# Kernel optimization log

Hardware: AMD Instinct MI355X
Metric: run time of the kernel (lower is better)

Reference implementation:

```python
"""Hybrid decoder block: parallel MoBA block-sparse attention + GLA linear attention,
merged by per-channel sigmoid gates (Griffin-style), followed by a SwiGLU FFN, with
sandwich RMSNorm (Gemma-2 style) around both sub-layers.

Inputs : x (BATCH, SEQ, D_MODEL) float32, plus per-layer parameters stacked on a
         leading DEPTH axis.
Output : (BATCH, SEQ, D_MODEL)
"""
import jax, jax.numpy as jnp
from jax import lax
import numpy as np

D_MODEL = 4096
BATCH = 4
SEQ = 2048
DEPTH = 1

EPS = 1e-6
MOBA_HEAD_DIM = 128
MOBA_HEADS = D_MODEL // 256
MOBA_WIDTH = MOBA_HEADS * MOBA_HEAD_DIM
MOBA_BLOCK = 256
MOBA_TOPK = 3
MOBA_QCHUNK = 16
ROPE_THETA = 10000.0
GLA_HEADS = D_MODEL // 512
GLA_K_WIDTH = D_MODEL // 2
GLA_V_WIDTH = D_MODEL
GLA_DK = GLA_K_WIDTH // GLA_HEADS
GLA_DV = GLA_V_WIDTH // GLA_HEADS
GLA_GATE_RANK = 16
GLA_GATE_TAU = 16.0
GLA_CHUNK = 64
D_FF = -(-8 * D_MODEL // (3 * 256)) * 256
IN_SPLITS = (MOBA_WIDTH, MOBA_WIDTH, MOBA_WIDTH,
             GLA_K_WIDTH, GLA_K_WIDTH, GLA_V_WIDTH,
             GLA_V_WIDTH, GLA_GATE_RANK,
             D_MODEL, D_MODEL)
IN_COLS = sum(IN_SPLITS)


def _rmsnorm(x, g):
    xf = x.astype(jnp.float32)
    y = xf * lax.rsqrt(jnp.mean(xf * xf, axis=-1, keepdims=True) + EPS)
    return (y * g.astype(jnp.float32)).astype(x.dtype)


def _split_cols(u, sizes):
    idx = [int(v) for v in np.cumsum(sizes)[:-1]]
    return jnp.split(u, idx, axis=-1)


def _rope(x, pos):
    d = x.shape[-1]
    half = d // 2
    inv_freq = ROPE_THETA ** (-jnp.arange(half, dtype=jnp.float32) / half)
    ang = pos.astype(jnp.float32)[:, None] * inv_freq[None, :]
    cos = jnp.cos(ang)[None, :, None, :]
    sin = jnp.sin(ang)[None, :, None, :]
    xf = x.astype(jnp.float32)
    x1, x2 = xf[..., :half], xf[..., half:]
    out = jnp.concatenate([x1 * cos - x2 * sin, x2 * cos + x1 * sin], axis=-1)
    return out.astype(x.dtype)


def _moba_attention(q, k, v):
    """MoBA: q, k, v (B, S, H, D) -> (B, S, H*D).
    Each query scores every fully-past key block by q . mean(k_block), keeps the
    top min(TOPK, #past blocks), gathers those blocks' keys/values and attends to
    them jointly with its own block (causal inside it)."""
    B, S, H, D = q.shape
    s_pad = -(-S // MOBA_BLOCK) * MOBA_BLOCK
    pad = ((0, 0), (0, s_pad - S), (0, 0), (0, 0))
    q, k, v = [jnp.pad(t, pad).transpose(0, 2, 1, 3) for t in (q, k, v)]
    nb = s_pad // MOBA_BLOCK
    scale = D ** -0.5
    kb = k.reshape(B, H, nb, MOBA_BLOCK, D)
    vb = v.reshape(B, H, nb, MOBA_BLOCK, D)

    kmean = jnp.mean(kb.astype(jnp.float32), axis=3)
    gate = jnp.einsum('bhsd,bhnd->bhsn', q.astype(jnp.float32), kmean)
    q_blk = jnp.arange(s_pad) // MOBA_BLOCK
    past = jnp.arange(nb)[None, :] < q_blk[:, None]
    gate = jnp.where(past[None, None], gate, -jnp.inf)
    k_sel = min(MOBA_TOPK, nb)
    top_val, top_idx = lax.top_k(gate, k_sel)
    top_ok = jnp.isfinite(top_val)

    n_chunks = s_pad // MOBA_QCHUNK
    qc = q.reshape(B, H, n_chunks, MOBA_QCHUNK, D).transpose(2, 0, 1, 3, 4)
    idx_c = top_idx.reshape(B, H, n_chunks, MOBA_QCHUNK, k_sel).transpose(2, 0, 1, 3, 4)
    ok_c = top_ok.reshape(B, H, n_chunks, MOBA_QCHUNK, k_sel).transpose(2, 0, 1, 3, 4)
    b_ix = jnp.arange(B)[:, None, None, None]
    h_ix = jnp.arange(H)[None, :, None, None]

    def chunk(args):
        c, qi, ii, oki = args
        q0 = c * MOBA_QCHUNK
        own = q0 // MOBA_BLOCK
        k_g = kb[b_ix, h_ix, ii]
        v_g = vb[b_ix, h_ix, ii]
        s_sel = jnp.einsum('bhqd,bhqtkd->bhqtk', qi, k_g).astype(jnp.float32) * scale
        s_sel = jnp.where(oki[..., None], s_sel, -jnp.inf)
        s_sel = s_sel.reshape(B, H, MOBA_QCHUNK, k_sel * MOBA_BLOCK)
        k_own = lax.dynamic_index_in_dim(kb, own, axis=2, keepdims=False)
        v_own = lax.dynamic_index_in_dim(vb, own, axis=2, keepdims=False)
        s_own = jnp.einsum('bhqd,bhkd->bhqk', qi, k_own).astype(jnp.float32) * scale
        qpos = q0 + jnp.arange(MOBA_QCHUNK)
        kpos = own * MOBA_BLOCK + jnp.arange(MOBA_BLOCK)
        s_own = jnp.where((kpos[None, :] <= qpos[:, None])[None, None], s_own, -jnp.inf)
        p = jax.nn.softmax(jnp.concatenate([s_sel, s_own], axis=-1), axis=-1).astype(v.dtype)
        p_sel = p[..., :k_sel * MOBA_BLOCK].reshape(B, H, MOBA_QCHUNK, k_sel, MOBA_BLOCK)
        p_own = p[..., k_sel * MOBA_BLOCK:]
        return (jnp.einsum('bhqtk,bhqtkd->bhqd', p_sel, v_g)
                + jnp.einsum('bhqk,bhkd->bhqd', p_own, v_own))

    o = lax.map(chunk, (jnp.arange(n_chunks), qc, idx_c, ok_c))
    o = o.transpose(1, 0, 3, 2, 4).reshape(B, s_pad, H * D)
    return o[:, :S]


def _gla(q, k, v, log_a):
    """Chunked gated linear attention.
    q, k, log_a: (B, S, H, DK); v: (B, S, H, DV) -> (B, S, H, DV) float32.
    S_t = diag(a_t) S_{t-1} + k_t^T v_t ;  o_t = q_t S_t (q scaled by DK^-0.5)."""
    B, S, H, DK = q.shape
    DV = v.shape[-1]
    nc = S // GLA_CHUNK

    def chunked(t):
        return t.astype(jnp.float32).reshape(B, nc, GLA_CHUNK, H, t.shape[-1]).transpose(1, 0, 3, 2, 4)

    qc = chunked(q) * (DK ** -0.5)
    kc = chunked(k)
    vc = chunked(v)
    bcum = jnp.cumsum(chunked(log_a), axis=3)
    b_last = bcum[:, :, :, -1:, :]
    q_dec = qc * jnp.exp(bcum)
    k_inv = kc * jnp.exp(-bcum)
    k_to_end = kc * jnp.exp(b_last - bcum)
    causal = jnp.tril(jnp.ones((GLA_CHUNK, GLA_CHUNK), dtype=bool))
    attn = jnp.einsum('nbhid,nbhjd->nbhij', q_dec, k_inv)
    attn = jnp.where(causal, attn, 0.0)
    o_intra = jnp.einsum('nbhij,nbhjv->nbhiv', attn, vc)

    def step(state, inp):
        q_d, k_e, v_c, dl = inp
        o = jnp.einsum('bhid,bhdv->bhiv', q_d, state)
        state = jnp.exp(dl)[:, :, 0, :, None] * state + jnp.einsum('bhjd,bhjv->bhdv', k_e, v_c)
        return state, o

    s0 = jnp.zeros((B, H, DK, DV), jnp.float32)
    _, o_inter = lax.scan(step, s0, (q_dec, k_to_end, vc, b_last))
    o = o_intra + o_inter
    return o.transpose(1, 0, 3, 2, 4).reshape(B, S, H, DV)


def _mixer(h, w_in, gla_gate_up, gla_gate_bias, gla_out_norm_g,
           w_branch_moba, w_branch_gla, w_out):
    B, S, _ = h.shape
    u = h @ w_in
    mq, mk, mv, gq, gk, gv, gr, ga_down, g_moba, g_gla = _split_cols(u, IN_SPLITS)
    pos = jnp.arange(S)
    mq = _rope(mq.reshape(B, S, MOBA_HEADS, MOBA_HEAD_DIM), pos)
    mk = _rope(mk.reshape(B, S, MOBA_HEADS, MOBA_HEAD_DIM), pos)
    mv = mv.reshape(B, S, MOBA_HEADS, MOBA_HEAD_DIM)
    y_moba = _moba_attention(mq, mk, mv) @ w_branch_moba
    log_a = jax.nn.log_sigmoid((ga_down @ gla_gate_up + gla_gate_bias).astype(jnp.float32)) / GLA_GATE_TAU
    o = _gla(gq.reshape(B, S, GLA_HEADS, GLA_DK),
             gk.reshape(B, S, GLA_HEADS, GLA_DK),
             gv.reshape(B, S, GLA_HEADS, GLA_DV),
             log_a.reshape(B, S, GLA_HEADS, GLA_DK)).astype(h.dtype)
    o = _rmsnorm(o, gla_out_norm_g).reshape(B, S, GLA_V_WIDTH) * jax.nn.silu(gr)
    y_gla = o @ w_branch_gla
    merged = jax.nn.sigmoid(g_moba) * y_moba + jax.nn.sigmoid(g_gla) * y_gla
    return merged @ w_out


def _swiglu(h, w_gate, w_up, w_down):
    return (jax.nn.silu(h @ w_gate) * (h @ w_up)) @ w_down


def setup_inputs(seed: int = 0) -> dict:
    key = jax.random.key(seed)
    ks = jax.random.split(key, 16)
    f32 = jnp.float32

    def dense(k, fan_in, fan_out):
        return jax.random.normal(k, (DEPTH, fan_in, fan_out), f32) * fan_in ** -0.5

    def gain(k, n):
        return 1.0 + 0.02 * jax.random.normal(k, (DEPTH, n), f32)

    return {
        "x": jax.random.normal(ks[0], (BATCH, SEQ, D_MODEL), f32),
        "pre_mix_norm_g": gain(ks[1], D_MODEL),
        "w_in": dense(ks[2], D_MODEL, IN_COLS),
        "gla_gate_up": dense(ks[3], GLA_GATE_RANK, GLA_K_WIDTH),
        "gla_gate_bias": 0.1 * jax.random.normal(ks[4], (DEPTH, GLA_K_WIDTH), f32),
        "gla_out_norm_g": gain(ks[5], GLA_DV),
        "w_branch_moba": dense(ks[6], MOBA_WIDTH, D_MODEL),
        "w_branch_gla": dense(ks[7], GLA_V_WIDTH, D_MODEL),
        "w_out": dense(ks[8], D_MODEL, D_MODEL),
        "post_mix_norm_g": gain(ks[9], D_MODEL),
        "pre_ffn_norm_g": gain(ks[10], D_MODEL),
        "w_ffn_gate": dense(ks[11], D_MODEL, D_FF),
        "w_ffn_up": dense(ks[12], D_MODEL, D_FF),
        "w_ffn_down": dense(ks[13], D_FF, D_MODEL),
        "post_ffn_norm_g": gain(ks[14], D_MODEL),
    }


def reference(x, pre_mix_norm_g, w_in, gla_gate_up, gla_gate_bias, gla_out_norm_g,
              w_branch_moba, w_branch_gla, w_out, post_mix_norm_g, pre_ffn_norm_g,
              w_ffn_gate, w_ffn_up, w_ffn_down, post_ffn_norm_g):
    for layer in range(DEPTH):
        h = _rmsnorm(x, pre_mix_norm_g[layer])
        y = _mixer(h, w_in[layer], gla_gate_up[layer], gla_gate_bias[layer],
                   gla_out_norm_g[layer], w_branch_moba[layer], w_branch_gla[layer],
                   w_out[layer])
        x = x + _rmsnorm(y, post_mix_norm_g[layer])
        h = _rmsnorm(x, pre_ffn_norm_g[layer])
        y = _swiglu(h, w_ffn_gate[layer], w_ffn_up[layer], w_ffn_down[layer])
        x = x + _rmsnorm(y, post_ffn_norm_g[layer])
    return x
```

## Files before the change

### kernel.hip

```cpp
#include <hip/hip_runtime.h>
#include <cstdio>
#include <cstdint>
#include <cstring>
namespace pg8 {
#define PG8_LAS __attribute__((address_space(3)))
typedef unsigned short bf16_t;
typedef short bf16x8 __attribute__((ext_vector_type(8)));
typedef float f32x4 __attribute__((ext_vector_type(4)));
typedef unsigned u32x4 __attribute__((ext_vector_type(4)));
constexpr int BM = 256, BK = 64, HALF = 128, HTB = HALF * BK * 2  , STAGE_BYTES = 8 * HTB, NXCD = 8, WGM = 8;

__host__ __device__ __forceinline__ int lds_byte(int r, int c) { const int st = (r >> 4) * 2 + (c >> 5), rr = r & 15, cc = c & 31, ob = rr * 64 + cc * 2; return st * 1024 + (ob ^ (((ob >> 9) & 1) << 5)); }
__host__ __device__ __forceinline__ void stage_rc(int b, int& R, int& C) { const int st = b / 1024, sb = b % 1024, swz = sb ^ (((sb >> 9) & 1) << 5); R = (st >> 1) * 16 + swz / 64; C = (st & 1) * 32 + (swz % 64) / 2; }
__host__ __device__ __forceinline__ int perm32(int rho) { const int n = rho >> 4, i = rho & 15; return 8 * (i >> 2) + 4 * n + (i & 3); }

struct Unit { int pm, pn; };
struct Gemm { const bf16_t* A; const bf16_t* Bt; int M, N, K; };

struct StaticOrder {
    int nM, nN, nwg, G, c;
    __host__ __device__ void init(int M, int N, int G_, int c_) { nM = M / BM; nN = N / BM; nwg = nM * nN; G = G_; c = c_; }
    __host__ __device__ bool next(int i, Unit& u) const {
        const long L = (long)i * G + c; if (L >= nwg) return false;
        int wgid = (int)L; { const int q = nwg / NXCD, r = nwg % NXCD, xcd = wgid % NXCD, off = wgid / NXCD; wgid = (xcd < r ? xcd * (q + 1) : r * (q + 1) + (xcd - r) * q) + off; }
// ... 117 lines not shown
        if constexpr (ALIGN_EPI) { if (wr == 0) PG8_BAR; }
        if constexpr (!Epi::AFTER_DRAIN) { E(acc, cur, wr, wc, fr, fq); S.done(cur); }
        if (!has_next) break;
#pragma unroll
        for (int a = 0; a < 2; ++a)
#pragma unroll
            for (int b = 0; b < 2; ++b)
#pragma unroll
                for (int m = 0; m < 4; ++m)
#pragma unroll
                    for (int n = 0; n < 2; ++n) acc[a][b][m][n] = (f32x4){0.f, 0.f, 0.f, 0.f};
        cur = nxt; cA = nA; cB = nB; ++ui;
        if constexpr (ALIGN_EPI) { if (wr == 1) PG8_BAR; }
    }
    PG8_WAIT_V(0);
    if constexpr (!ALIGN_EPI) { if (wr == 0) PG8_BAR; }
    PG8_BAR;
    if constexpr (Epi::AFTER_DRAIN) { E.fused(acc, cur, wr, wc, fr, fq, lds, wid, lane); S.done(cur); }
#undef PG8_SA
#undef PG8_SB
#undef PG8_STAGE
#undef PG8_LDA
#undef PG8_LDB
#undef PG8_MMA
#undef PG8_WAIT_V
#undef PG8_WAIT_L
#undef PG8_BAR
#undef PG8_SCHED
}
}

namespace pg8 {
struct EpiBf16Plain {
    static constexpr bool PERM = true, AFTER_DRAIN = false;
    bf16_t* O; int ldc;
    __device__ __forceinline__ void operator()(const f32x4 (&acc)[2][2][4][2], const Unit& u, int wr, int wc, int fr, int fq) const {
        const int row0 = u.pm * BM + wr * 64 + fr; const int col0 = u.pn * BM + wc * 32 + 8 * fq;
#pragma unroll
        for (int ai = 0; ai < 2; ++ai)
#pragma unroll
            for (int m = 0; m < 4; ++m) { bf16_t* rowp = O + (size_t)(row0 + ai * HALF + m * 16) * ldc + col0;
#pragma unroll
                for (int bj = 0; bj < 2; ++bj) { const f32x4 v0 = acc[ai][bj][m][0], v1 = acc[ai][bj][m][1];
                    u32x4 w; w.x = cvt_pk_bf16(v0[0], v0[1]); w.y = cvt_pk_bf16(v0[2], v0[3]); w.z = cvt_pk_bf16(v1[0], v1[1]); w.w = cvt_pk_bf16(v1[2], v1[3]);
                    *(u32x4*)(rowp + bj * HALF) = w; } }
    }
};
}

namespace pg8 {
__device__ __forceinline__ float sigm(float x) { return __builtin_amdgcn_rcpf(1.f + __expf(-x)); }
struct EpiSwiGLU {
    static constexpr bool PERM = true, AFTER_DRAIN = false;
    bf16_t* O; int ldc; const float* rs;
    __device__ __forceinline__ void operator()(const f32x4 (&acc)[2][2][4][2], const Unit& u, int wr, int wc, int fr, int fq) const {
        const int row0 = u.pm * BM + wr * 64 + fr; const int col0 = u.pn * HALF + wc * 32 + 8 * fq;
#pragma unroll
        for (int ai = 0; ai < 2; ++ai)
#pragma unroll
            for (int m = 0; m < 4; ++m) { bf16_t* rowp = O + (size_t)(row0 + ai * HALF + m * 16) * ldc + col0; float v[8]; const float r = rs[row0 + ai * HALF + m * 16];
#pragma unroll
                for (int n = 0; n < 2; ++n)
#pragma unroll
                    for (int e = 0; e < 4; ++e) { const float g = acc[ai][0][m][n][e] * r, up = acc[ai][1][m][n][e] * r; v[4 * n + e] = g * sigm(g) * up; }
                u32x4 w; w.x = cvt_pk_bf16(v[0], v[1]); w.y = cvt_pk_bf16(v[2], v[3]); w.z = cvt_pk_bf16(v[4], v[5]); w.w = cvt_pk_bf16(v[6], v[7]);
                *(u32x4*)rowp = w; }
    }
};
struct EpiGateF32 {
    static constexpr bool PERM = true, AFTER_DRAIN = false;
    bf16_t* Y; int ldc; const bf16_t* G; int ldg;
    __device__ __forceinline__ void operator()(const f32x4 (&acc)[2][2][4][2], const Unit& u, int wr, int wc, int fr, int fq) const {
        const int row0 = u.pm * BM + wr * 64 + fr; const int col0 = u.pn * BM + wc * 32 + 8 * fq;
#pragma unroll
        for (int ai = 0; ai < 2; ++ai)
#pragma unroll
            for (int m = 0; m < 4; ++m) { const size_t r = (size_t)(row0 + ai * HALF + m * 16);
#pragma unroll
                for (int bj = 0; bj < 2; ++bj) { const u32x4 g = *(const u32x4*)(G + r * ldg + col0 + bj * HALF); f32x4 o0, o1;
#pragma unroll
                    for (int e = 0; e < 2; ++e) { o0[2 * e] = sigm(__uint_as_float(g[e] << 16)) * acc[ai][bj][m][0][2 * e]; o0[2 * e + 1] = sigm(__uint_as_float(g[e] & 0xffff0000u)) * acc[ai][bj][m][0][2 * e + 1];
                        o1[2 * e] = sigm(__uint_as_float(g[2 + e] << 16)) * acc[ai][bj][m][1][2 * e]; o1[2 * e + 1] = sigm(__uint_as_float(g[2 + e] & 0xffff0000u)) * acc[ai][bj][m][1][2 * e + 1]; }
                    u32x4 w; w.x = cvt_pk_bf16(o0[0], o0[1]); w.y = cvt_pk_bf16(o0[2], o0[3]); w.z = cvt_pk_bf16(o1[0], o1[1]); w.w = cvt_pk_bf16(o1[2], o1[3]);
                    *(u32x4*)(Y + r * ldc + col0 + bj * HALF) = w; } }
    }
};
struct EpiMergeBf16 {
    static constexpr bool PERM = true, AFTER_DRAIN = false;
    bf16_t* O; int ldc; const bf16_t* Y; const bf16_t* G; int ldg;
    __device__ __forceinline__ void operator()(const f32x4 (&acc)[2][2][4][2], const Unit& u, int wr, int wc, int fr, int fq) const {
        const int row0 = u.pm * BM + wr * 64 + fr; const int col0 = u.pn * BM + wc * 32 + 8 * fq;
#pragma unroll
        for (int ai = 0; ai < 2; ++ai)
#pragma unroll
            for (int m = 0; m < 4; ++m) { const size_t r = (size_t)(row0 + ai * HALF + m * 16);
#pragma unroll
                for (int bj = 0; bj < 2; ++bj) { const u32x4 g = *(const u32x4*)(G + r * ldg + col0 + bj * HALF); const u32x4 yw = *(const u32x4*)(Y + r * ldc + col0 + bj * HALF); const f32x4 y0 = {__uint_as_float(yw[0] << 16), __uint_as_float(yw[0] & 0xffff0000u), __uint_as_float(yw[1] << 16), __uint_as_float(yw[1] & 0xffff0000u)}, y1 = {__uint_as_float(yw[2] << 16), __uint_as_float(yw[2] & 0xffff0000u), __uint_as_float(yw[3] << 16), __uint_as_float(yw[3] & 0xffff0000u)}; f32x4 o0, o1;
#pragma unroll
                    for (int e = 0; e < 2; ++e) { o0[2 * e] = y0[2 * e] + sigm(__uint_as_float(g[e] << 16)) * acc[ai][bj][m][0][2 * e]; o0[2 * e + 1] = y0[2 * e + 1] + sigm(__uint_as_float(g[e] & 0xffff0000u)) * acc[ai][bj][m][0][2 * e + 1];
                        o1[2 * e] = y1[2 * e] + sigm(__uint_as_float(g[2 + e] << 16)) * acc[ai][bj][m][1][2 * e]; o1[2 * e + 1] = y1[2 * e + 1] + sigm(__uint_as_float(g[2 + e] & 0xffff0000u)) * acc[ai][bj][m][1][2 * e + 1]; }
                    u32x4 w; w.x = cvt_pk_bf16(o0[0], o0[1]); w.y = cvt_pk_bf16(o0[2], o0[3]); w.z = cvt_pk_bf16(o1[0], o1[1]); w.w = cvt_pk_bf16(o1[2], o1[3]);
                    *(u32x4*)(O + r * ldc + col0 + bj * HALF) = w; } }
    }
};
}

namespace pg8 {
struct EpiIn {
    static constexpr bool PERM = true, AFTER_DRAIN = false;
    bf16_t* O; int ldc; const float* CS; const float* SN; float* KS;
    __device__ __forceinline__ void operator()(const f32x4 (&acc)[2][2][4][2], const Unit& u, int wr, int wc, int fr_, int fq_) const {
        int fr = fr_, fq = fq_; asm volatile("" : "+v"(fr), "+v"(fq));
        const int row0 = u.pm * BM + wr * 64 + fr; const int col0 = u.pn * BM + wc * 32 + 8 * fq;
        if (u.pn >= 16) {
#pragma unroll
            for (int ai = 0; ai < 2; ++ai)
#pragma unroll
// ... 425 lines not shown
#undef GF_SUPD
#undef GF_TR4
#pragma unroll
        for (int it = 0; it < 4; ++it) { const f32x4 o = oa[it]; float sq = (o[0] * o[0] + o[1] * o[1]) + (o[2] * o[2] + o[3] * o[3]);
            *(GF_LAS float*)(lds + L_SSX + (16 * it + l15) * PSX + (4 * w + g) * 4) = sq;
            float m0 = __uint_as_float(sg[it].x << 16), m1 = __uint_as_float(sg[it].x & 0xffff0000u), m2 = __uint_as_float(sg[it].y << 16), m3 = __uint_as_float(sg[it].y & 0xffff0000u);
            m0 = m0 * __builtin_amdgcn_rcpf(1.f + __expf(-m0)); m1 = m1 * __builtin_amdgcn_rcpf(1.f + __expf(-m1)); m2 = m2 * __builtin_amdgcn_rcpf(1.f + __expf(-m2)); m3 = m3 * __builtin_amdgcn_rcpf(1.f + __expf(-m3));
            u32x2 ov; ov.x = cvtpk(o[0] * g4[0] * m0, o[1] * g4[1] * m1); ov.y = cvtpk(o[2] * g4[2] * m2, o[3] * g4[3] * m3);
            ovp[it] = ov; }
        asm volatile("s_waitcnt lgkmcnt(0)" ::: "memory"); __syncthreads();
        { float ws[8];
#pragma unroll
            for (int k = 0; k < 8; ++k) { const f32x4 a = *(const GF_LAS f32x4*)(lds + L_SSX + (8 * w + (lane & 7)) * PSX + 16 * k); ws[k] = (a[0] + a[1]) + (a[2] + a[3]); }
            ssp = ((ws[0] + ws[1]) + (ws[2] + ws[3])) + ((ws[4] + ws[5]) + (ws[6] + ws[7])); }
    }
    GF_PUBLISH(31); GF_RSTD(30);
    asm volatile("s_waitcnt lgkmcnt(0)" ::: "memory"); __syncthreads();
    GF_FINAL(30);
#pragma unroll
    for (int it = 0; it < 4; ++it) ovq[it] = ovp[it];
    ssq = ssp; pv = -1.f;
    __syncthreads();
    GF_RSTD(31);
    asm volatile("s_waitcnt lgkmcnt(0)" ::: "memory"); __syncthreads();
    GF_FINAL(31);
    __syncthreads();
#undef GF_RSTD
#undef GF_PUBLISH
#undef GF_PEEK
#undef GF_FINAL
#undef GF_LOAD
#undef GF_LOAD_Q
#undef GF_LOAD_K
#undef GF_LOAD_V
}
#undef GF_FRAG
}

constexpr int D_MODEL = 4096, BATCH = 4, SEQ = 2048, MTOK = BATCH * SEQ;
constexpr int IN_COLS = 26640, IN_PAD = 26624;
constexpr int OFF_MQ = 0, OFF_MK = 2048, OFF_MV = 4096, OFF_GQ = 6144, OFF_GK = 8192, OFF_GV = 10240, OFF_GR = 14336, OFF_SM = 18432, OFF_SG = 22528, GA_SRC = 18432  , GA_ROW = 26624  ;
constexpr int D_FF = 11008;
constexpr float EPS = 1e-6f;
constexpr int NWAVES = 8, NTHR = 512;
constexpr int WD_SPLIT = 256;
constexpr int LDS_BYTES = 147456, MISC_OFF = 131072;

struct Params {
    const float* in[15]; float* out; unsigned char* ws; unsigned* ctl;
    int ph_lo, ph_hi;
};
struct Ctx { int tid, lane, wave, G, bid; LAS unsigned char* lds; };

constexpr int CV_GK_OFF = 8 * 8448;
__device__ __forceinline__ void conv_stage_gain(const Ctx& c, const float* __restrict__ g, int K) { __syncthreads(); for (int i = c.tid; i < K; i += NTHR) *(LAS float*)(c.lds + CV_GK_OFF + 4 * i) = g[i]; __syncthreads(); }
template <int MODE, int KG = 8, bool KSC = false> __device__ __forceinline__ void conv_items(const Ctx& c, const float* __restrict__ W, int K, int N, bf16_t* __restrict__ Bt, int row_off, int u_begin = 0, int u_end = 0x7fffffff) {
    LAS unsigned* scr = (LAS unsigned*)(c.lds + c.wave * 8448);
    typedef float f4v_ __attribute__((ext_vector_type(4)));
    const int lane = c.lane, cq = lane & 15, r = lane >> 4; constexpr int NG = 8 / KG; const int nblk = (N + 63) / 64, nbg = (nblk + NG - 1) / NG, nunits_all = nbg * (K / (64 * KG)), nunits = nunits_all < u_end ? nunits_all : u_end;
#define CV_COORD(U_) const int kb_ = ((U_) / nbg) * KG + (c.wave % KG), nb_ = ((U_) % nbg) * NG + (c.wave / KG); const int k0 = kb_ * 64, n0 = nb_ * 64; const bool live = ((U_) < nunits) && (nb_ < nblk); const bool ok = (n0 + 4 * cq) < N;
  \

#define CV_LOAD(v_, U_) do { const int Uc_ = ((U_) < nunits) ? (U_) : nunits - 1; int kb_ = (Uc_ / nbg) * KG + (c.wave % KG), nb_ = (Uc_ % nbg) * NG + (c.wave / KG); nb_ = nb_ < nblk ? nb_ : nblk - 1; \
        const int k0 = kb_ * 64, n0 = nb_ * 64; const bool ok = (n0 + 4 * cq) < N; const int nc_ = ok ? (n0 + 4 * cq) : (N - 4); \
        _Pragma("unroll") for (int i = 0; i < 16; ++i) { const int kk = 8 * (i >> 1) + 2 * r + (i & 1); f4v_ t_ = __builtin_nontemporal_load((const f4v_*)(W + (size_t)(k0 + kk) * N + nc_)); \
            if (!ok) t_ = (f4v_){0.f, 0.f, 0.f, 0.f}; v_[i] = t_; } } while (0)
#define CV_PROC(v_, U_) do { CV_COORD(U_) (void)ok; if (live) { \
        _Pragma("unroll") for (int m = 0; m < 8; ++m) { const int kp = 4 * m + r;         \
            float ga_ = 1.f, gb_ = 1.f; if (KSC) { typedef float f2g_ __attribute__((ext_vector_type(2))); const f2g_ gg_ = *(const LAS f2g_*)(c.lds + CV_GK_OFF + 4 * (k0 + 2 * kp)); ga_ = gg_[0]; gb_ = gg_[1]; } \
            scr[(4 * cq + 0) * 33 + kp] = pk2(v_[2 * m][0] * ga_, v_[2 * m + 1][0] * gb_); scr[(4 * cq + 1) * 33 + kp] = pk2(v_[2 * m][1] * ga_, v_[2 * m + 1][1] * gb_); \
            scr[(4 * cq + 2) * 33 + kp] = pk2(v_[2 * m][2] * ga_, v_[2 * m + 1][2] * gb_); scr[(4 * cq + 3) * 33 + kp] = pk2(v_[2 * m][3] * ga_, v_[2 * m + 1][3] * gb_); } \
        LDS_WAIT(); asm volatile("" ::: "memory"); \
        _Pragma("unroll") for (int ps = 0; ps < 4; ++ps) { const int nn = (lane >> 2) + 16 * ps, q = lane & 3; const LAS unsigned* sp = scr + nn * 33 + 8 * q; \
            uint4 o0, o1; o0.x = sp[0]; o0.y = sp[1]; o0.z = sp[2]; o0.w = sp[3]; o1.x = sp[4]; o1.y = sp[5]; o1.z = sp[6]; o1.w = sp[7]; \
            const int n = n0 + nn; const int drow = (MODE == 0) ? (row_off + n) : (MODE == 1) ? ((n >> 7) * 256 + (n & 127) + row_off) : ((n < 4096) ? ((n & ~127) + 8 * ((n & 63) >> 2) + 4 * ((n >> 6) & 1) + (n & 3)) : (n < GA_SRC) ? n : (n < GA_SRC + 16) ? (GA_ROW + n - GA_SRC) : (n - 16)) + row_off; \
            if (n < N) { uint4* dp = (uint4*)(Bt + (size_t)drow * K + k0 + 16 * q); dp[0] = o0; dp[1] = o1; } } \
        LDS_WAIT(); asm volatile("" ::: "memory"); } } while (0)
    f4v_ va[16], vb[16];
    CV_LOAD(va, u_begin + c.bid);
    for (int U = u_begin + c.bid; U < nunits; U += 2 * c.G) {
        CV_LOAD(vb, U + c.G);
        CV_PROC(va, U);
        CV_LOAD(va, U + 2 * c.G);
        CV_PROC(vb, U + c.G);
    }
#undef CV_COORD
#undef CV_LOAD
#undef CV_PROC
}
__device__ __forceinline__ void rmsnorm_rows_bf16(const Ctx& c, const float* __restrict__ x, const float* __restrict__ g, bf16_t* __restrict__ out) {
    typedef float f4v_ __attribute__((ext_vector_type(4)));
    const int lane = c.lane, stride = c.G * NWAVES; const float4* gr = (const float4*)g + lane;
#define RN_LOAD(v_, row_) do { if ((row_) < MTOK) { const f4v_* xr = (const f4v_*)(x + (size_t)(row_) * D_MODEL) + lane; _Pragma("unroll") for (int j = 0; j < 16; ++j) v_[j] = xr[64 * j]; } } while (0)
#define RN_PROC(v_, row_) do { if ((row_) < MTOK) { float s = 0.f; \
        _Pragma("unroll") for (int j = 0; j < 16; ++j) s += v_[j][0] * v_[j][0] + v_[j][1] * v_[j][1] + v_[j][2] * v_[j][2] + v_[j][3] * v_[j][3]; \
        const float rstd = rsqrtf(wave_sum(s) * (1.f / D_MODEL) + EPS); uint2* o = (uint2*)(out + (size_t)(row_) * D_MODEL) + lane; \
        _Pragma("unroll") for (int j = 0; j < 16; ++j) { const float4 gg = gr[64 * j]; uint2 w; w.x = pk2(v_[j][0] * rstd * gg.x, v_[j][1] * rstd * gg.y); w.y = pk2(v_[j][2] * rstd * gg.z, v_[j][3] * rstd * gg.w); o[64 * j] = w; \
            if ((j & 3) == 3) asm volatile("" ::: "memory"); } } } while (0)
    f4v_ va[16], vb[16];
    const int row0 = c.bid * NWAVES + c.wave; RN_LOAD(va, row0);
    for (int row = row0; row < MTOK; row += 2 * stride) { RN_LOAD(vb, row + stride); RN_PROC(va, row); RN_LOAD(va, row + 2 * stride); RN_PROC(vb, row + stride); }
#undef RN_LOAD
#undef RN_PROC
}
__device__ __forceinline__ void rope_table_phase(const Ctx& c, float* __restrict__ CS, float* __restrict__ SN) {
    for (int i = c.bid * NTHR + c.tid; i < SEQ * 64; i += c.G * NTHR) { const int j = i & 63, pos = i >> 6;
        const float inv_freq = powf(10000.f, -(float)j / 64.f); const float ang = (float)pos * inv_freq; CS[i] = cosf(ang); SN[i] = sinf(ang); }
}
__device__ __forceinline__ void gla_prep_phase(const Ctx& c, const bf16_t* __restrict__ u, const bf16_t* __restrict__ hrows, const bf16_t* __restrict__ wga, const float* __restrict__ up, const float* __restrict__ bias, float* __restrict__ DEC,
                                               bf16_t* __restrict__ Qd, bf16_t* __restrict__ Ki) {
    LAS float* ga = (LAS float*)c.lds; LAS float* gap = ga + 1024;
    for (int item = c.bid; item < (MTOK / 64) * 2; item += c.G) { const int ci = item >> 1, col = (item & 1) * 1024 + 2 * c.tid;
        __syncthreads();
        unsigned qc[16], kc[16], qn[16], kn[16];
#define PREP_LOAD(q_, k_, tb_) do { _Pragma("unroll") for (int i = 0; i < 16; ++i) { const size_t row_ = (size_t)ci * 64 + (tb_) + i; q_[i] = *(const unsigned*)(u + row_ * IN_PAD + OFF_GQ + col); k_[i] = *(const unsigned*)(u + row_ * IN_PAD + OFF_GK + col); } } while (0)
        PREP_LOAD(qc, kc, 0);
        {
            const int mt = c.wave & 3, kh = c.wave >> 2, l15 = c.lane & 15, lq = c.lane >> 4; pg8::f32x4 a4 = {0.f, 0.f, 0.f, 0.f};
            const bf16_t* hp = hrows + (size_t)(ci * 64 + 16 * mt + l15) * 4096 + 2048 * kh + 8 * lq; const bf16_t* wp = wga + (size_t)l15 * 4096 + 2048 * kh + 8 * lq;
#pragma unroll 16
            for (int ks = 0; ks < 64; ++ks) { const pg8::bf16x8 hf = *(const pg8::bf16x8*)(hp + 32 * ks), wf = *(const pg8::bf16x8*)(wp + 32 * ks); a4 = __builtin_amdgcn_mfma_f32_16x16x32_bf16(hf, wf, a4, 0, 0, 0); }
#pragma unroll
            for (int r = 0; r < 4; ++r) gap[kh * 1024 + (16 * mt + 4 * lq + r) * 16 + l15] = a4[r];
            asm volatile("s_waitcnt lgkmcnt(0)" ::: "memory"); __syncthreads();
            ga[c.tid] = gap[c.tid] + gap[1024 + c.tid]; ga[512 + c.tid] = gap[512 + c.tid] + gap[1536 + c.tid]; }
        float up0[16], up1[16];
#pragma unroll
        for (int r = 0; r < 16; ++r) { const float2 v = *(const float2*)(up + r * 2048 + col); up0[r] = v.x; up1[r] = v.y; }
        const float2 bs = *(const float2*)(bias + col);
        asm volatile("s_waitcnt lgkmcnt(0)" ::: "memory"); __syncthreads();
        float bl0 = 0.f, bl1 = 0.f;
        for (int t = 0; t < 64; ++t) { float x0 = bs.x, x1 = bs.y;
#pragma unroll
            for (int r = 0; r < 16; ++r) { const float g = ga[t * 16 + r]; x0 += g * up0[r]; x1 += g * up1[r]; }
            bl0 += (fminf(x0, 0.f) - __logf(1.f + __expf(-fabsf(x0)))) * 0.0625f; bl1 += (fminf(x1, 0.f) - __logf(1.f + __expf(-fabsf(x1)))) * 0.0625f; }
        *(float2*)(DEC + (size_t)ci * 2048 + col) = make_float2(__expf(bl0), __expf(bl1));
        float bc0 = 0.f, bc1 = 0.f;
#pragma unroll 1
        for (int tb = 0; tb < 64; tb += 16) {
            if (tb + 16 < 64) PREP_LOAD(qn, kn, tb + 16);
            asm volatile("" ::: "memory");
#pragma unroll
          for (int i = 0; i < 16; ++i) { const int t = tb + i; float x0 = bs.x, x1 = bs.y; const size_t row = (size_t)ci * 64 + t;
            const unsigned qw = qc[i], kw = kc[i];
#pragma unroll
            for (int r = 0; r < 16; ++r) { const float g = ga[t * 16 + r]; x0 += g * up0[r]; x1 += g * up1[r]; }
            bc0 += (fminf(x0, 0.f) - __logf(1.f + __expf(-fabsf(x0)))) * 0.0625f; bc1 += (fminf(x1, 0.f) - __logf(1.f + __expf(-fabsf(x1)))) * 0.0625f;
            const float q0 = __uint_as_float(qw << 16), q1 = __uint_as_float(qw & 0xffff0000u), k0 = __uint_as_float(kw << 16), k1 = __uint_as_float(kw & 0xffff0000u);
            const float e0 = __expf(bc0), e1 = __expf(bc1);
            *(unsigned*)(Qd + row * 2048 + col) = pk2(q0 * 0.0625f * e0, q1 * 0.0625f * e1);
            *(unsigned*)(Ki + row * 2048 + col) = pk2(k0 * __expf(-bc0), k1 * __expf(-bc1)); }
            asm volatile("" ::: "memory");
#pragma unroll
            for (int i = 0; i < 16; ++i) { qc[i] = qn[i]; kc[i] = kn[i]; }
        }
#undef PREP_LOAD
    }
    __syncthreads();
}
__device__ __forceinline__ void resnorm1_phase(const Ctx& c, const float* __restrict__ x, const bf16_t* y, const float* __restrict__ g1, const float* __restrict__ g2, float* __restrict__ rstd1, bf16_t* __restrict__ h2, bf16_t* x1b) {
    const int lane = c.lane;
    for (int row = c.bid * NWAVES + c.wave; row < MTOK; row += c.G * NWAVES) {
        const uint2* yr = (const uint2*)(y + (size_t)row * D_MODEL) + lane; uint2* x1o = (uint2*)(x1b + (size_t)row * D_MODEL) + lane; const float4* xr = (const float4*)(x + (size_t)row * D_MODEL) + lane;
        uint2 yw[16]; float4 v[16]; float s = 0.f;
#pragma unroll
        for (int j = 0; j < 16; ++j) yw[j] = yr[64 * j];
#pragma unroll
        for (int j = 0; j < 16; ++j) v[j] = xr[64 * j];
        asm volatile("" ::: "memory");
#pragma unroll
        for (int j = 0; j < 16; ++j) { const float a = __uint_as_float(yw[j].x << 16), b = __uint_as_float(yw[j].x & 0xffff0000u), cc = __uint_as_float(yw[j].y << 16), d = __uint_as_float(yw[j].y & 0xffff0000u); s += a * a + b * b + cc * cc + d * d; }
        const float rstd = rsqrtf(wave_sum(s) * (1.f / D_MODEL) + EPS); float s2 = 0.f;
#pragma unroll
        for (int j = 0; j < 16; ++j) asm volatile("" : "+v"(yw[j].x), "+v"(yw[j].y));
#pragma unroll
        for (int j = 0; j < 16; ++j) { const float4 gg = ((const float4*)g1)[lane + 64 * j];
            v[j].x = v[j].x + __uint_as_float(yw[j].x << 16) * rstd * gg.x; v[j].y = v[j].y + __uint_as_float(yw[j].x & 0xffff0000u) * rstd * gg.y;
            v[j].z = v[j].z + __uint_as_float(yw[j].y << 16) * rstd * gg.z; v[j].w = v[j].w + __uint_as_float(yw[j].y & 0xffff0000u) * rstd * gg.w;
            s2 += v[j].x * v[j].x + v[j].y * v[j].y + v[j].z * v[j].z + v[j].w * v[j].w;
            { uint2 w1; w1.x = pk2(v[j].x, v[j].y); w1.y = pk2(v[j].z, v[j].w); x1o[64 * j] = w1; }
            if ((j & 3) == 3) asm volatile("" ::: "memory"); }
        const float rstd2 = rsqrtf(wave_sum(s2) * (1.f / D_MODEL) + EPS);
        if (lane == 0) rstd1[row] = rstd2;
    }
}
__device__ __forceinline__ void resnorm2_phase(const Ctx& c, const bf16_t* __restrict__ x1b, const bf16_t* __restrict__ y2, const float* __restrict__ g2, float* __restrict__ out) {
    const int lane = c.lane;
    for (int row = c.bid * NWAVES + c.wave; row < MTOK; row += c.G * NWAVES) {
        const uint2* yr = (const uint2*)(y2 + (size_t)row * D_MODEL) + lane; const uint2* xr = (const uint2*)(x1b + (size_t)row * D_MODEL) + lane; float4* xo = (float4*)(out + (size_t)row * D_MODEL) + lane;
        uint2 yw[16], xw[16]; float s = 0.f;
#pragma unroll
        for (int j = 0; j < 16; ++j) yw[j] = yr[64 * j];
#pragma unroll
        for (int j = 0; j < 16; ++j) xw[j] = xr[64 * j];
        asm volatile("" ::: "memory");
#pragma unroll
        for (int j = 0; j < 16; ++j) { const float a = __uint_as_float(yw[j].x << 16), b = __uint_as_float(yw[j].x & 0xffff0000u), cc = __uint_as_float(yw[j].y << 16), d = __uint_as_float(yw[j].y & 0xffff0000u); s += a * a + b * b + cc * cc + d * d; }
        const float rstd = rsqrtf(wave_sum(s) * (1.f / D_MODEL) + EPS);
#pragma unroll
        for (int j = 0; j < 16; ++j) asm volatile("" : "+v"(yw[j].x), "+v"(yw[j].y));
#pragma unroll
        for (int j = 0; j < 16; ++j) { const float4 gg = ((const float4*)g2)[lane + 64 * j]; const uint2 xq = xw[j], y2q = yw[j];
            float4 o;
            o.x = __uint_as_float(xq.x << 16) + __uint_as_float(y2q.x << 16) * rstd * gg.x; o.y = __uint_as_float(xq.x & 0xffff0000u) + __uint_as_float(y2q.x & 0xffff0000u) * rstd * gg.y;
            o.z = __uint_as_float(xq.y << 16) + __uint_as_float(y2q.y << 16) * rstd * gg.z; o.w = __uint_as_float(xq.y & 0xffff0000u) + __uint_as_float(y2q.y & 0xffff0000u) * rstd * gg.w;
            xo[64 * j] = o; if ((j & 3) == 3) asm volatile("" ::: "memory"); }
    }
}

__device__ __forceinline__ void gla_norm_apply_phase(const Ctx& c, bf16_t* __restrict__ A, const float* __restrict__ SSQ) {
    const int lane = c.lane, stride = c.G * NWAVES;
    for (int row0 = c.bid * NWAVES + c.wave; row0 < MTOK; row0 += 4 * stride) {
        uint4 v[4][8]; float sq[4];
#pragma unroll
        for (int q = 0; q < 4; ++q) { const int row = row0 + q * stride; sq[q] = 0.f;
            if (row < MTOK) { const uint4* ar = (const uint4*)(A + (size_t)row * 4096) + lane;
#pragma unroll
                for (int j = 0; j < 8; ++j) v[q][j] = ar[64 * j];
                sq[q] = SSQ[(size_t)row * 32 + (lane & 31)]; } }
        asm volatile("" ::: "memory");
#pragma unroll
        for (int q = 0; q < 4; ++q) { const int row = row0 + q * stride;
            if (row < MTOK) { uint4* ar = (uint4*)(A + (size_t)row * 4096) + lane;
                float t = sq[q]; t += __shfl_xor(t, 1); t += __shfl_xor(t, 2); const float rr = rsqrtf(t * (1.f / 512.f) + EPS);
#pragma unroll
                for (int j = 0; j < 8; ++j) { const float rj = __int_as_float(__builtin_amdgcn_readlane(__float_as_int(rr), 4 * j)); uint4 o; const unsigned w4[4] = {v[q][j].x, v[q][j].y, v[q][j].z, v[q][j].w}; unsigned o4[4];
#pragma unroll
                    for (int e = 0; e < 4; ++e) o4[e] = pk2(__uint_as_float(w4[e] << 16) * rj, __uint_as_float(w4[e] & 0xffff0000u) * rj);
                    o.x = o4[0]; o.y = o4[1]; o.z = o4[2]; o.w = o4[3]; ar[64 * j] = o; } } }
    }
}

constexpr size_t MiB = 1u << 20;
constexpr size_t WS_CTL = 0, CTL_ZERO_BYTES = 512 * 1024;
constexpr size_t WS_KS = 128 * 1024, WS_CS = 512 * 1024;
constexpr int CW_BAR = 0, CW_QHEAD = 8192, CW_QCONV = 8192 + 64;
// ... 38 lines not shown
#define SEAM(k) do { if (IN(k)) xcd_barrier(bar); } while (0)
    unsigned char* ws = p.ws;
#define xin ((const float*)p.in[0])
#define g_premix ((const float*)p.in[1])
#define w_in ((const float*)p.in[2])
#define gate_up ((const float*)p.in[3])
#define gate_bias ((const float*)p.in[4])
#define g_glanorm ((const float*)p.in[5])
#define w_bm ((const float*)p.in[6])
#define w_bg ((const float*)p.in[7])
#define w_out ((const float*)p.in[8])
#define g_postmix ((const float*)p.in[9])
#define g_preffn ((const float*)p.in[10])
#define w_fg ((const float*)p.in[11])
#define w_fu ((const float*)p.in[12])
#define w_fd ((const float*)p.in[13])
#define g_postffn ((const float*)p.in[14])
#define outp (p.out)
#define WmT ((bf16_t*)(ws + WS_WM))
#define WgT ((bf16_t*)(ws + WS_WG))
#define WoT ((bf16_t*)(ws + WS_WO))
#define WguT ((bf16_t*)(ws + WS_WGU))
#define WdT ((bf16_t*)(ws + WS_WD))
#define WinT ((bf16_t*)(ws + WS_RA))
#define MQ ((bf16_t*)(ws + WS_RA))
#define MK (MQ + (size_t)MTOK * 2048)
#define MV (MQ + (size_t)MTOK * 2048 * 2)
#define BC ((float*)(MQ + (size_t)MTOK * 2048 * 3))
#define ymoba ((bf16_t*)(ws + WS_RA + 2 * MiB))
#define ybuf ((bf16_t*)(ws + WS_RA + 2 * MiB))
#define ubuf ((bf16_t*)(ws + WS_RU))
#define gu ((bf16_t*)(ws + WS_RU))
#define hbuf ((bf16_t*)(ws + WS_RH))
#define h2 ((bf16_t*)(ws + WS_RH))
#define Qd ((bf16_t*)(ws + WS_RO))
#define Ki (Qd + (size_t)MTOK * 2048)
#define Ke (Qd + (size_t)MTOK * 2048 * 2)
#define ygla ((float*)(ws + WS_RO))
#define y2 ((bf16_t*)(ws + WS_RO))
#define ST ((bf16_t*)(ws + WS_ST))
#define Am ((bf16_t*)(ws + WS_AM))
#define Ag ((bf16_t*)(ws + WS_AG))
#define mg ((bf16_t*)(ws + WS_MG))
#define KS ((float*)(ws + WS_KS))
#define SSQb ((float*)(ws + WS_RO + 100 * MiB))
#define RS1 ((float*)(ws + WS_KM + 524288))
#define CSt ((float*)(ws + WS_CS))
#define SNt ((float*)(ws + WS_KM))
#define DEC ((float*)(ws + WS_RA))
#define hid ((bf16_t*)(ws + WS_HID))

    if (IN(0)) { FRESH(); } if (IN(0)) {
        conv_items<2>(c, w_in, 4096, IN_COLS, WinT, 0);
        conv_items<0, 4>(c, w_fd, D_FF, 4096, WdT, 0, 0, WD_SPLIT);
        rmsnorm_rows_bf16(c, xin, g_premix, hbuf);
        rope_table_phase(c, CSt, SNt);
    }
    SEAM(0);
    if (IN(1)) { FRESH(); } if (IN(1)) { pg8::EpiIn E{ubuf, IN_PAD, CSt, SNt, KS}; gemm_run(c, hbuf, WinT, MTOK, IN_PAD, 4096, E); }
    SEAM(1);
    if (IN(2)) { FRESH(); } if (IN(2)) { gla_prep_phase(c, ubuf, hbuf, WinT + (size_t)GA_ROW * 4096, gate_up, gate_bias, DEC, Qd, Ki);
        for (int i = c.bid * NTHR + c.tid; i < MTOK * 32; i += c.G * NTHR) __hip_atomic_store(SSQb + i, -1.f, __ATOMIC_RELAXED, __HIP_MEMORY_SCOPE_AGENT); }
    SEAM(2);
    if (IN(4)) { FRESH(); } if (IN(4)) {
        const int half = c.G >> 1;
        if (c.bid < half) {
            for (int it = c.bid; it < BATCH * 8 * 4; it += half) { const int hh = it & 7, dvs = (it >> 3) & 3, b = it >> 5; const size_t t0 = (size_t)(b * SEQ);
                gf::fused_unit(Qd + t0 * 2048 + hh * 256, Ki + t0 * 2048 + hh * 256, ubuf + t0 * IN_PAD + OFF_GV + hh * 512 + dvs * 128, IN_PAD,
                               ubuf + t0 * IN_PAD + OFF_GR + hh * 512 + dvs * 128, IN_PAD, DEC + (size_t)(b * 32) * 2048 + hh * 256, g_glanorm + dvs * 128,
                               Ag + t0 * 4096 + hh * 512 + dvs * 128, 4096, SSQb + (size_t)((b * 8 + hh) * 32) * 256, dvs, c.lds); }
        }
        for (;;) { __syncthreads(); if (c.tid == 0) *(volatile LAS unsigned*)(c.lds + MISC_OFF + 64) = atomicAdd(p.ctl + CW_QHEAD, 1u); __syncthreads();
            const int it = (int)__builtin_amdgcn_readfirstlane(*(volatile LAS unsigned*)(c.lds + MISC_OFF + 64)); if (it >= BATCH * 16 * 4) break;
            const int pr = (it >> 3) & 3, hd = (it & 7) + 8 * ((it >> 5) & 1), b = it >> 6;
#pragma unroll 1
            for (int k = 0; k < 2; ++k) { const int qb = k ? 7 - pr : pr; const size_t q0 = (size_t)(b * SEQ + qb * 256) * IN_PAD + hd * 128, k0 = (size_t)(b * SEQ) * IN_PAD + hd * 128;
                mb::moba_unit(ubuf + OFF_MQ + q0, ubuf + OFF_MK + k0, ubuf + OFF_MV + k0, Am + (size_t)(b * SEQ + qb * 256) * 2048 + hd * 128, KS + (size_t)((b * 16 + hd) * 8) * 128, qb, (char*)lds_raw); } }
        if (c.bid >= half) { FRESH();
            Ctx c2 = c; c2.bid = c.bid - half; c2.G = c.G - half;
            conv_items<0>(c2, w_bg, 4096, 4096, WgT, 0); conv_items<0>(c2, w_out, 4096, 4096, WoT, 0); }
        else if (half > 0) { FRESH(); Ctx c2 = c; c2.G = half; conv_items<0>(c2, w_bm, 2048, 4096, WmT, 0); }
        conv_stage_gain(c, g_preffn, 4096);
        for (;;) { __syncthreads(); if (c.tid == 0) *(volatile LAS unsigned*)(c.lds + MISC_OFF + 64) = atomicAdd(p.ctl + CW_QCONV, 1u); __syncthreads();
            const int q = (int)__builtin_amdgcn_readfirstlane(*(volatile LAS unsigned*)(c.lds + MISC_OFF + 64)); if (q >= 2 * 344) break;
            FRESH(); Ctx c1 = c; c1.bid = 0; c1.G = 1; const int up = q >= 344, u0 = 4 * (up ? q - 344 : q);
            if (up) conv_items<1, 8, true>(c1, w_fu, 4096, D_FF, WguT, 128, u0, u0 + 4); else conv_items<1, 8, true>(c1, w_fg, 4096, D_FF, WguT, 0, u0, u0 + 4); }
    }
    SEAM(4);
    if (IN(6)) { FRESH(); } if (IN(6)) {
        { pg8::EpiGateF32 E{ymoba, 4096, ubuf + OFF_SM, IN_PAD}; gemm_run(c, Am, WmT, MTOK, 4096, 2048, E); }
        { pg8::EpiMergeBf16 E{mg, 4096, ymoba, ubuf + OFF_SG, IN_PAD}; gemm_run(c, Ag, WgT, MTOK, 4096, 4096, E); } }
    SEAM(6);
    if (IN(8)) { FRESH(); } if (IN(8)) gemm_call<0>(c, mg, WoT, ybuf, MTOK, 4096, 4096, 4096);
    SEAM(8);
    if (IN(9)) { FRESH(); } if (IN(9)) resnorm1_phase(c, xin, ybuf, g_postmix, g_preffn, RS1, h2, ybuf);
    SEAM(9);
    if (IN(10)) { FRESH(); } if (IN(10)) { pg8::EpiSwiGLU E{hid, D_FF, RS1}; gemm_run(c, ybuf, WguT, MTOK, 2 * D_FF, 4096, E);
        const int nun = (MTOK / 256) * (2 * D_FF / 256), full = nun / c.G, rem = nun - full * c.G;
        if (rem > 0 && c.bid >= rem) { FRESH(); Ctx c2 = c; c2.bid = c.bid - rem; c2.G = c.G - rem; __syncthreads(); conv_items<0, 4>(c2, w_fd, D_FF, 4096, WdT, 0, WD_SPLIT); }
        else if (rem == 0) { conv_items<0, 4>(c, w_fd, D_FF, 4096, WdT, 0, WD_SPLIT); } }
    SEAM(10);
    if (IN(12)) { FRESH(); } if (IN(12)) gemm_call<0>(c, hid, WdT, y2, MTOK, 4096, D_FF, 4096);
    SEAM(12);
    if (IN(13)) { FRESH(); } if (IN(13)) resnorm2_phase(c, ybuf, y2, g_postffn, outp);
#undef IN
#undef SEAM
}
#undef xin
#undef g_premix
#undef w_in
#undef gate_up
#undef gate_bias
#undef g_glanorm
#undef w_bm
#undef w_bg
#undef w_out
#undef g_postmix
#undef g_preffn
#undef w_fg
#undef w_fu
#undef w_fd
#undef g_postffn
#undef outp
#undef WmT
#undef WgT
#undef WoT
#undef WguT
#undef WdT
#undef WinT
#undef MQ
#undef MK
#undef MV
#undef BC
#undef ymoba
#undef ybuf
#undef ubuf
#undef gu
#undef hbuf
#undef h2
#undef Qd
#undef Ki
#undef Ke
#undef ygla
#undef y2
#undef ST
#undef Am
#undef Ag
#undef mg
#undef KS
#undef SSQb
// ... 28 lines not shown
```

Measured before the change: 4.605 ms.

## Materialize pre-FFN normalized activations instead of folding norm into weights and epilogue

The pre-FFN RMSNorm is no longer folded into the FFN gate/up weight conversion (per-K gain scaling) and the SwiGLU epilogue (per-row rstd scaling). Instead, the residual-norm phase writes a normalized bf16 h2 tensor, and the gate/up GEMM reads it directly. The first slice of the down-projection weight conversion moves from phase 0 into the dynamic conversion queue that runs alongside attention. The intent is to shorten phase 0, cut gain staging and per-element multiplies, and balance the conversion work, at the cost of an extra full-activation write in the resnorm phase.

```diff
diff --git a/kernel.hip b/kernel.hip
--- a/kernel.hip
+++ b/kernel.hip
@@ -193,17 +193,17 @@
 __device__ __forceinline__ float sigm(float x) { return __builtin_amdgcn_rcpf(1.f + __expf(-x)); }
 struct EpiSwiGLU {
     static constexpr bool PERM = true, AFTER_DRAIN = false;
-    bf16_t* O; int ldc; const float* rs;
+    bf16_t* O; int ldc;
     __device__ __forceinline__ void operator()(const f32x4 (&acc)[2][2][4][2], const Unit& u, int wr, int wc, int fr, int fq) const {
         const int row0 = u.pm * BM + wr * 64 + fr; const int col0 = u.pn * HALF + wc * 32 + 8 * fq;
 #pragma unroll
         for (int ai = 0; ai < 2; ++ai)
 #pragma unroll
-            for (int m = 0; m < 4; ++m) { bf16_t* rowp = O + (size_t)(row0 + ai * HALF + m * 16) * ldc + col0; float v[8]; const float r = rs[row0 + ai * HALF + m * 16];
+            for (int m = 0; m < 4; ++m) { bf16_t* rowp = O + (size_t)(row0 + ai * HALF + m * 16) * ldc + col0; float v[8];
 #pragma unroll
                 for (int n = 0; n < 2; ++n)
 #pragma unroll
-                    for (int e = 0; e < 4; ++e) { const float g = acc[ai][0][m][n][e] * r, up = acc[ai][1][m][n][e] * r; v[4 * n + e] = g * sigm(g) * up; }
+                    for (int e = 0; e < 4; ++e) { const float g = acc[ai][0][m][n][e], up = acc[ai][1][m][n][e]; v[4 * n + e] = g * sigm(g) * up; }
                 u32x4 w; w.x = cvt_pk_bf16(v[0], v[1]); w.y = cvt_pk_bf16(v[2], v[3]); w.z = cvt_pk_bf16(v[4], v[5]); w.w = cvt_pk_bf16(v[6], v[7]);
                 *(u32x4*)rowp = w; }
     }
@@ -735,9 +735,7 @@
 };
 struct Ctx { int tid, lane, wave, G, bid; LAS unsigned char* lds; };
 
-constexpr int CV_GK_OFF = 8 * 8448;
-__device__ __forceinline__ void conv_stage_gain(const Ctx& c, const float* __restrict__ g, int K) { __syncthreads(); for (int i = c.tid; i < K; i += NTHR) *(LAS float*)(c.lds + CV_GK_OFF + 4 * i) = g[i]; __syncthreads(); }
-template <int MODE, int KG = 8, bool KSC = false> __device__ __forceinline__ void conv_items(const Ctx& c, const float* __restrict__ W, int K, int N, bf16_t* __restrict__ Bt, int row_off, int u_begin = 0, int u_end = 0x7fffffff) {
+template <int MODE, int KG = 8> __device__ __forceinline__ void conv_items(const Ctx& c, const float* __restrict__ W, int K, int N, bf16_t* __restrict__ Bt, int row_off, int u_begin = 0, int u_end = 0x7fffffff) {
     LAS unsigned* scr = (LAS unsigned*)(c.lds + c.wave * 8448);
     typedef float f4v_ __attribute__((ext_vector_type(4)));
     const int lane = c.lane, cq = lane & 15, r = lane >> 4; constexpr int NG = 8 / KG; const int nblk = (N + 63) / 64, nbg = (nblk + NG - 1) / NG, nunits_all = nbg * (K / (64 * KG)), nunits = nunits_all < u_end ? nunits_all : u_end;
@@ -750,9 +748,8 @@
             if (!ok) t_ = (f4v_){0.f, 0.f, 0.f, 0.f}; v_[i] = t_; } } while (0)
 #define CV_PROC(v_, U_) do { CV_COORD(U_) (void)ok; if (live) { \
         _Pragma("unroll") for (int m = 0; m < 8; ++m) { const int kp = 4 * m + r;         \
-            float ga_ = 1.f, gb_ = 1.f; if (KSC) { typedef float f2g_ __attribute__((ext_vector_type(2))); const f2g_ gg_ = *(const LAS f2g_*)(c.lds + CV_GK_OFF + 4 * (k0 + 2 * kp)); ga_ = gg_[0]; gb_ = gg_[1]; } \
-            scr[(4 * cq + 0) * 33 + kp] = pk2(v_[2 * m][0] * ga_, v_[2 * m + 1][0] * gb_); scr[(4 * cq + 1) * 33 + kp] = pk2(v_[2 * m][1] * ga_, v_[2 * m + 1][1] * gb_); \
-            scr[(4 * cq + 2) * 33 + kp] = pk2(v_[2 * m][2] * ga_, v_[2 * m + 1][2] * gb_); scr[(4 * cq + 3) * 33 + kp] = pk2(v_[2 * m][3] * ga_, v_[2 * m + 1][3] * gb_); } \
+            scr[(4 * cq + 0) * 33 + kp] = pk2(v_[2 * m][0], v_[2 * m + 1][0]); scr[(4 * cq + 1) * 33 + kp] = pk2(v_[2 * m][1], v_[2 * m + 1][1]); \
+            scr[(4 * cq + 2) * 33 + kp] = pk2(v_[2 * m][2], v_[2 * m + 1][2]); scr[(4 * cq + 3) * 33 + kp] = pk2(v_[2 * m][3], v_[2 * m + 1][3]); } \
         LDS_WAIT(); asm volatile("" ::: "memory"); \
         _Pragma("unroll") for (int ps = 0; ps < 4; ++ps) { const int nn = (lane >> 2) + 16 * ps, q = lane & 3; const LAS unsigned* sp = scr + nn * 33 + 8 * q; \
             uint4 o0, o1; o0.x = sp[0]; o0.y = sp[1]; o0.z = sp[2]; o0.w = sp[3]; o1.x = sp[4]; o1.y = sp[5]; o1.z = sp[6]; o1.w = sp[7]; \
@@ -854,6 +851,7 @@
 #pragma unroll
         for (int j = 0; j < 16; ++j) { const float a = __uint_as_float(yw[j].x << 16), b = __uint_as_float(yw[j].x & 0xffff0000u), cc = __uint_as_float(yw[j].y << 16), d = __uint_as_float(yw[j].y & 0xffff0000u); s += a * a + b * b + cc * cc + d * d; }
         const float rstd = rsqrtf(wave_sum(s) * (1.f / D_MODEL) + EPS); float s2 = 0.f;
+        if (lane == 0) rstd1[row] = rstd;
 #pragma unroll
         for (int j = 0; j < 16; ++j) asm volatile("" : "+v"(yw[j].x), "+v"(yw[j].y));
 #pragma unroll
@@ -864,7 +862,9 @@
             { uint2 w1; w1.x = pk2(v[j].x, v[j].y); w1.y = pk2(v[j].z, v[j].w); x1o[64 * j] = w1; }
             if ((j & 3) == 3) asm volatile("" ::: "memory"); }
         const float rstd2 = rsqrtf(wave_sum(s2) * (1.f / D_MODEL) + EPS);
-        if (lane == 0) rstd1[row] = rstd2;
+        uint2* o = (uint2*)(h2 + (size_t)row * D_MODEL) + lane;
+#pragma unroll
+        for (int j = 0; j < 16; ++j) { const float4 gg = ((const float4*)g2)[lane + 64 * j]; uint2 w; w.x = pk2(v[j].x * rstd2 * gg.x, v[j].y * rstd2 * gg.y); w.y = pk2(v[j].z * rstd2 * gg.z, v[j].w * rstd2 * gg.w); o[64 * j] = w; if ((j & 3) == 3) asm volatile("" ::: "memory"); }
     }
 }
 __device__ __forceinline__ void resnorm2_phase(const Ctx& c, const bf16_t* __restrict__ x1b, const bf16_t* __restrict__ y2, const float* __restrict__ g2, float* __restrict__ out) {
@@ -1009,8 +1009,7 @@
 
     if (IN(0)) { FRESH(); } if (IN(0)) {
         conv_items<2>(c, w_in, 4096, IN_COLS, WinT, 0);
-        conv_items<0, 4>(c, w_fd, D_FF, 4096, WdT, 0, 0, WD_SPLIT);
-        rmsnorm_rows_bf16(c, xin, g_premix, hbuf);
+                rmsnorm_rows_bf16(c, xin, g_premix, hbuf);
         rope_table_phase(c, CSt, SNt);
     }
     SEAM(0);
@@ -1037,11 +1036,12 @@
             Ctx c2 = c; c2.bid = c.bid - half; c2.G = c.G - half;
             conv_items<0>(c2, w_bg, 4096, 4096, WgT, 0); conv_items<0>(c2, w_out, 4096, 4096, WoT, 0); }
         else if (half > 0) { FRESH(); Ctx c2 = c; c2.G = half; conv_items<0>(c2, w_bm, 2048, 4096, WmT, 0); }
-        conv_stage_gain(c, g_preffn, 4096);
         for (;;) { __syncthreads(); if (c.tid == 0) *(volatile LAS unsigned*)(c.lds + MISC_OFF + 64) = atomicAdd(p.ctl + CW_QCONV, 1u); __syncthreads();
-            const int q = (int)__builtin_amdgcn_readfirstlane(*(volatile LAS unsigned*)(c.lds + MISC_OFF + 64)); if (q >= 2 * 344) break;
-            FRESH(); Ctx c1 = c; c1.bid = 0; c1.G = 1; const int up = q >= 344, u0 = 4 * (up ? q - 344 : q);
-            if (up) conv_items<1, 8, true>(c1, w_fu, 4096, D_FF, WguT, 128, u0, u0 + 4); else conv_items<1, 8, true>(c1, w_fg, 4096, D_FF, WguT, 0, u0, u0 + 4); }
+            const int q = (int)__builtin_amdgcn_readfirstlane(*(volatile LAS unsigned*)(c.lds + MISC_OFF + 64)); if (q >= 2 * 344 + WD_SPLIT / 4) break;
+            FRESH(); Ctx c1 = c; c1.bid = 0; c1.G = 1;
+            if (q >= 2 * 344) { const int u0 = 4 * (q - 2 * 344); conv_items<0, 4>(c1, w_fd, D_FF, 4096, WdT, 0, u0, u0 + 4); }
+            else { const int up = q >= 344, u0 = 4 * (up ? q - 344 : q);
+                if (up) conv_items<1>(c1, w_fu, 4096, D_FF, WguT, 128, u0, u0 + 4); else conv_items<1>(c1, w_fg, 4096, D_FF, WguT, 0, u0, u0 + 4); } }
     }
     SEAM(4);
     if (IN(6)) { FRESH(); } if (IN(6)) {
@@ -1052,7 +1052,7 @@
     SEAM(8);
     if (IN(9)) { FRESH(); } if (IN(9)) resnorm1_phase(c, xin, ybuf, g_postmix, g_preffn, RS1, h2, ybuf);
     SEAM(9);
-    if (IN(10)) { FRESH(); } if (IN(10)) { pg8::EpiSwiGLU E{hid, D_FF, RS1}; gemm_run(c, ybuf, WguT, MTOK, 2 * D_FF, 4096, E);
+    if (IN(10)) { FRESH(); } if (IN(10)) { pg8::EpiSwiGLU E{hid, D_FF}; gemm_run(c, h2, WguT, MTOK, 2 * D_FF, 4096, E);
         const int nun = (MTOK / 256) * (2 * D_FF / 256), full = nun / c.G, rem = nun - full * c.G;
         if (rem > 0 && c.bid >= rem) { FRESH(); Ctx c2 = c; c2.bid = c.bid - rem; c2.G = c.G - rem; __syncthreads(); conv_items<0, 4>(c2, w_fd, D_FF, 4096, WdT, 0, WD_SPLIT); }
         else if (rem == 0) { conv_items<0, 4>(c, w_fd, D_FF, 4096, WdT, 0, WD_SPLIT); } }
```

New measurement: 4.597 ms. No clear change (-0.2%).
